# Kernel tuning notes

Measured on AMD Instinct MI355X. Metric: run time of the kernel, lower is better.

## Reference

```python
"""Two layers of a hybrid streaming encoder trunk (parallel head groups, Hymba-style), run for
two request groups that share the same parameters.

Layer (sandwich norm):
  h   = RMSNorm_pre(x)
  P   = h @ w_in   -> [q|k|v (3*512) | z (512) | b (4) | a (4) | B (512) | C (512) | H (512)]
  group A (gated DeltaNet, 4 heads x 128): causal depthwise conv(4) + SiLU on q/k/v, L2-norm q,k,
          beta = sigmoid(b), log-decay g = -exp(A_log) * softplus(a + dt_bias),
          S_t = exp(g_t) (I - beta_t k_t k_t^T) S_{t-1} + beta_t k_t v_t^T,  o_t = S_t^T q_t,
          o = RMSNorm_head(o) * SiLU(z)
  group B (short gated conv, 512 channels): y = B * causal_dwconv3(C * H)
  x   = x + RMSNorm_post(concat(o, y) @ w_o)
  x   = x + RMSNorm_post2(SwiGLU(RMSNorm_pre2(x)))

Inputs:
  x_prompt       (BATCH, SEQ, D_MODEL)          first SEQ frames of new streams (no history)
  x_sample       (DEC_BATCH, DEC_SEQ, D_MODEL)  next frames of running streams
  cache_gdn_conv (DEPTH, DEC_BATCH, 3, 1536)    last 3 pre-conv q/k/v rows
  state_gdn      (DEPTH, DEC_BATCH, 4, 128, 128) gated-delta state S [d_k, d_v]
  cache_sc_conv  (DEPTH, DEC_BATCH, 2, 512)     last 2 pre-conv (C*H) rows
  followed by the per-layer weights stacked on a leading DEPTH axis.

Output tuple:
  (y_prompt (BATCH, SEQ, D_MODEL),
   y_sample (DEC_BATCH, DEC_SEQ, D_MODEL),
   new_gdn_conv_prompt (DEPTH, BATCH, 3, 1536),
   new_state_gdn_prompt (DEPTH, BATCH, 4, 128, 128),
   new_sc_conv_prompt (DEPTH, BATCH, 2, 512),
   new_gdn_conv_sample (DEPTH, DEC_BATCH, 3, 1536),
   new_state_gdn_sample (DEPTH, DEC_BATCH, 4, 128, 128),
   new_sc_conv_sample (DEPTH, DEC_BATCH, 2, 512))
"""
import jax, jax.numpy as jnp
from jax import lax
import numpy as np

D_MODEL = 1024
BATCH = 2
SEQ = 16384
DEPTH = 2
DEC_BATCH = 16
DEC_SEQ = 16

CHUNK = 64
GDN_HEADS = 4
GDN_HEAD_DIM = 128
GDN_WIDTH = GDN_HEADS * GDN_HEAD_DIM
SC_WIDTH = D_MODEL - GDN_WIDTH
GDN_CONV = 4
SC_CONV = 3
D_FF = -(-8 * D_MODEL // (3 * 256)) * 256
EPS = 1e-6
OFF_QKV = 3 * GDN_WIDTH
OFF_Z = OFF_QKV + GDN_WIDTH
OFF_B = OFF_Z + GDN_HEADS
OFF_A = OFF_B + GDN_HEADS
OFF_SB = OFF_A + SC_WIDTH
OFF_SC = OFF_SB + SC_WIDTH
IN_DIM = OFF_SC + SC_WIDTH


def rmsnorm(x, g):
    xf = x.astype(jnp.float32)
    y = xf * lax.rsqrt(jnp.mean(xf * xf, axis=-1, keepdims=True) + EPS)
    return (y * g.astype(jnp.float32)).astype(x.dtype)


def l2norm(x):
    return x * lax.rsqrt(jnp.sum(x * x, axis=-1, keepdims=True) + EPS)


def causal_dwconv(x, prev, w):
    width = w.shape[0]
    L = x.shape[1]
    xp = jnp.concatenate([prev.astype(x.dtype), x], axis=1)
    y = xp[:, 0:L] * w[0]
    for i in range(1, width):
        y = y + xp[:, i:i + L] * w[i]
    return y, xp[:, xp.shape[1] - (width - 1):]


def gated_delta_rule(q, k, v, g, beta, S0, chunk):
    B, L, H, DK = q.shape
    DV = v.shape[-1]
    N = L // chunk

    def blk(t):
        return jnp.moveaxis(t.reshape((B, N, chunk, H) + t.shape[3:]), 3, 2)

    q, k, v, beta = blk(q), blk(k), blk(v), blk(beta)
    g = jnp.cumsum(blk(g), axis=-1)
    idx = jnp.arange(chunk)
    causal = idx[:, None] >= idx[None, :]
    strict = idx[:, None] > idx[None, :]
    decay = jnp.exp(jnp.where(causal, g[..., :, None] - g[..., None, :], -jnp.inf))
    kb = k * beta[..., None]
    A = jnp.where(strict, jnp.einsum('bnhid,bnhjd->bnhij', kb, k) * decay, 0.0)
    eye = jnp.eye(chunk, dtype=jnp.float32)
    rhs = jnp.concatenate([v * beta[..., None], kb * jnp.exp(g)[..., None]], axis=-1)
    sol = lax.linalg.triangular_solve(eye + A, rhs, left_side=True, lower=True, unit_diagonal=True)
    u, w = sol[..., :DV], sol[..., DV:]
    qk = jnp.einsum('bnhid,bnhjd->bnhij', q, k) * decay
    qg = q * jnp.exp(g)[..., None]
    g_last = g[..., -1]
    k_tail = k * jnp.exp(g_last[..., None] - g)[..., None]
    a_last = jnp.exp(g_last)

    def step(S, xs):
        qg_c, qk_c, u_c, w_c, kt_c, al_c = xs
        v_new = u_c - jnp.einsum('bhcd,bhde->bhce', w_c, S)
        o = jnp.einsum('bhcd,bhde->bhce', qg_c, S) + jnp.einsum('bhij,bhje->bhie', qk_c, v_new)
        S = S * al_c[..., None, None] + jnp.einsum('bhcd,bhce->bhde', kt_c, v_new)
        return S, o

    xs = tuple(jnp.moveaxis(t, 1, 0) for t in (qg, qk, u, w, k_tail, a_last))
    S, o = lax.scan(step, S0.astype(jnp.float32), xs)
    o = o.transpose(1, 0, 3, 2, 4).reshape(B, L, H, DV)
    return o, S


def hybrid_layer(x, conv_prev, S0, sc_prev, norm_mix_pre, w_in, conv_qkv_w, a_log, dt_bias,
                 gdn_norm_w, conv_sc_w, w_o, norm_mix_post, norm_ffn_pre, w_gate, w_up, w_down,
                 norm_ffn_post):
    B, L, _ = x.shape
    chunk = min(CHUNK, L)
    h = rmsnorm(x, norm_mix_pre)
    P = h @ w_in
    qkv_in = P[..., :OFF_QKV]
    z = P[..., OFF_QKV:OFF_Z]
    b_raw = P[..., OFF_Z:OFF_B].astype(jnp.float32)
    a_raw = P[..., OFF_B:OFF_A].astype(jnp.float32)
    sc_b = P[..., OFF_A:OFF_SB]
    sc_c = P[..., OFF_SB:OFF_SC]
    sc_h = P[..., OFF_SC:]

    qkv, conv_new = causal_dwconv(qkv_in, conv_prev, conv_qkv_w)
    qkv = jax.nn.silu(qkv.astype(jnp.float32))
    q = l2norm(qkv[..., :GDN_WIDTH].reshape(B, L, GDN_HEADS, GDN_HEAD_DIM)) * (GDN_HEAD_DIM ** -0.5)
    k = l2norm(qkv[..., GDN_WIDTH:2 * GDN_WIDTH].reshape(B, L, GDN_HEADS, GDN_HEAD_DIM))
    v = qkv[..., 2 * GDN_WIDTH:].reshape(B, L, GDN_HEADS, GDN_HEAD_DIM)
    beta = jax.nn.sigmoid(b_raw)
    g = -jnp.exp(a_log.astype(jnp.float32)) * jax.nn.softplus(a_raw + dt_bias.astype(jnp.float32))
    o, S_new = gated_delta_rule(q, k, v, g, beta, S0, chunk)
    zf = z.astype(jnp.float32).reshape(B, L, GDN_HEADS, GDN_HEAD_DIM)
    o = (rmsnorm(o, gdn_norm_w) * jax.nn.silu(zf)).reshape(B, L, GDN_WIDTH).astype(x.dtype)

    sc_y, sc_new = causal_dwconv(sc_c * sc_h, sc_prev, conv_sc_w)
    sc_out = sc_b * sc_y

    mix = jnp.concatenate([o, sc_out.astype(x.dtype)], axis=-1) @ w_o
    x = x + rmsnorm(mix, norm_mix_post)

    h = rmsnorm(x, norm_ffn_pre)
    f = (jax.nn.silu(h @ w_gate) * (h @ w_up)) @ w_down
    x = x + rmsnorm(f, norm_ffn_post)
    return x, conv_new, S_new, sc_new


def setup_inputs(seed: int = 0) -> dict:
    key = jax.random.key(seed)
    ks = jax.random.split(key, 24)
    f32 = jnp.float32

    def nrm(k, shape, scale):
        return jax.random.normal(k, shape, f32) * scale

    def gain(k, shape):
        return 1.0 + 0.02 * jax.random.normal(k, shape, f32)

    dt = jnp.exp(jax.random.uniform(ks[9], (DEPTH, GDN_HEADS), f32, np.log(1e-3), np.log(1e-1)))
    return {
        'x_prompt': nrm(ks[0], (BATCH, SEQ, D_MODEL), 1.0),
        'x_sample': nrm(ks[1], (DEC_BATCH, DEC_SEQ, D_MODEL), 1.0),
        'cache_gdn_conv': nrm(ks[2], (DEPTH, DEC_BATCH, GDN_CONV - 1, 3 * GDN_WIDTH), 1.0),
        'state_gdn': nrm(ks[3], (DEPTH, DEC_BATCH, GDN_HEADS, GDN_HEAD_DIM, GDN_HEAD_DIM), 0.05),
        'cache_sc_conv': nrm(ks[4], (DEPTH, DEC_BATCH, SC_CONV - 1, SC_WIDTH), 1.0),
        'norm_mix_pre': gain(ks[5], (DEPTH, D_MODEL)),
        'w_in': nrm(ks[6], (DEPTH, D_MODEL, IN_DIM), D_MODEL ** -0.5),
        'conv_qkv_w': nrm(ks[7], (DEPTH, GDN_CONV, 3 * GDN_WIDTH), GDN_CONV ** -0.5),
        'a_log': jnp.log(jax.random.uniform(ks[8], (DEPTH, GDN_HEADS), f32, 1.0, 16.0)),
        'dt_bias': dt + jnp.log(-jnp.expm1(-dt)),
        'gdn_norm_w': gain(ks[10], (DEPTH, GDN_HEAD_DIM)),
        'conv_sc_w': nrm(ks[11], (DEPTH, SC_CONV, SC_WIDTH), SC_CONV ** -0.5),
        'w_o': nrm(ks[12], (DEPTH, D_MODEL, D_MODEL), D_MODEL ** -0.5),
        'norm_mix_post': gain(ks[13], (DEPTH, D_MODEL)),
        'norm_ffn_pre': gain(ks[14], (DEPTH, D_MODEL)),
        'w_gate': nrm(ks[15], (DEPTH, D_MODEL, D_FF), D_MODEL ** -0.5),
        'w_up': nrm(ks[16], (DEPTH, D_MODEL, D_FF), D_MODEL ** -0.5),
        'w_down': nrm(ks[17], (DEPTH, D_FF, D_MODEL), D_FF ** -0.5),
        'norm_ffn_post': gain(ks[18], (DEPTH, D_MODEL)),
    }


def reference(x_prompt, x_sample, cache_gdn_conv, state_gdn, cache_sc_conv, norm_mix_pre, w_in,
              conv_qkv_w, a_log, dt_bias, gdn_norm_w, conv_sc_w, w_o, norm_mix_post, norm_ffn_pre,
              w_gate, w_up, w_down, norm_ffn_post):
    params = (norm_mix_pre, w_in, conv_qkv_w, a_log, dt_bias, gdn_norm_w, conv_sc_w, w_o,
              norm_mix_post, norm_ffn_pre, w_gate, w_up, w_down, norm_ffn_post)

    def run(x, conv0, s0, sc0):
        convs, states, scs = [], [], []
        for l in range(DEPTH):
            x, c, s, sc = hybrid_layer(x, conv0[l], s0[l], sc0[l], *[p[l] for p in params])
            convs.append(c)
            states.append(s)
            scs.append(sc)
        return x, jnp.stack(convs), jnp.stack(states), jnp.stack(scs)

    Bp = x_prompt.shape[0]
    zc = jnp.zeros((DEPTH, Bp, GDN_CONV - 1, 3 * GDN_WIDTH), x_prompt.dtype)
    zs = jnp.zeros((DEPTH, Bp, GDN_HEADS, GDN_HEAD_DIM, GDN_HEAD_DIM), jnp.float32)
    zsc = jnp.zeros((DEPTH, Bp, SC_CONV - 1, SC_WIDTH), x_prompt.dtype)
    y_prompt, conv_p, state_p, sc_p = run(x_prompt, zc, zs, zsc)
    y_sample, conv_s, state_s, sc_s = run(x_sample, cache_gdn_conv, state_gdn, cache_sc_conv)
    return (y_prompt, y_sample, conv_p, state_p, sc_p, conv_s, state_s, sc_s)
```

## Files before the change

### kernel.hip

```cpp
#include <hip/hip_runtime.h>
#include <hip/hip_cooperative_groups.h>
#include <cstdio>
namespace cg = cooperative_groups;

#define LAS __attribute__((address_space(3)))
typedef unsigned short bf16_t;
typedef short bf16x8 __attribute__((ext_vector_type(8)));
typedef float f32x4 __attribute__((ext_vector_type(4)));
typedef float f32x2 __attribute__((ext_vector_type(2)));
typedef unsigned u32x4 __attribute__((ext_vector_type(4)));
typedef unsigned u32x2 __attribute__((ext_vector_type(2)));
typedef __bf16 bf16v2 __attribute__((ext_vector_type(2)));
#define DI __device__ __forceinline__
DI int tid_fresh() { int t = threadIdx.x; asm volatile("" : "+v"(t)); return t; }
DI int bid_fresh() { int b = blockIdx.x; asm volatile("" : "+s"(b)); return b; }
DI unsigned char* ws_fresh(unsigned char* w) { asm volatile("" : "+s"(w)); return w; }

constexpr int DM = 1024, TT = 33024, TP = 32768, DFF = 2816, INDIM = 3592;
constexpr int NCHH = 2112;
constexpr int LDS_BYTES = 147456;

constexpr size_t SZ_WIN = (size_t)3584 * 1024 * 2, SZ_WO = (size_t)1024 * 1024 * 2, SZ_WGU = (size_t)5632 * 1024 * 2, SZ_WD = (size_t)1024 * 2816 * 2;
constexpr size_t OFF_WIN = 0;
constexpr size_t OFF_WO = OFF_WIN + 2 * SZ_WIN;
// ... 225 lines not shown
                bf16_t* rowp = base + (size_t)row * ldc + col0;
#pragma unroll
                for (int bj = 0; bj < 2; ++bj) {
                    const f32x4 v0 = acc[ai][bj][m][0], v1 = acc[ai][bj][m][1];
                    u32x4 w; w.x = pk_bf16(v0[0], v0[1]); w.y = pk_bf16(v0[2], v0[3]); w.z = pk_bf16(v1[0], v1[1]); w.w = pk_bf16(v1[2], v1[3]);
                    *(u32x4*)(rowp + bj * 128) = w;
                }
            }
    }
};
struct EpiRawSplit {
    bf16_t* C; float* racc;
    DI void operator()(const AccT& acc, const Unit& u, int wr, int wc, int fr, int fq) const {
        const int row0 = u.pm * 256 + wr * 64 + fr, col0 = u.pn * 256 + wc * 32 + 8 * fq;
        if (u.pm < 128) {
#pragma unroll
            for (int ai = 0; ai < 2; ++ai)
#pragma unroll
                for (int m = 0; m < 4; ++m) {
                    bf16_t* rowp = C + (size_t)(row0 + ai * 128 + m * 16) * 1024 + col0;
#pragma unroll
                    for (int bj = 0; bj < 2; ++bj) {
                        const f32x4 v0 = acc[ai][bj][m][0], v1 = acc[ai][bj][m][1];
                        u32x4 w; w.x = pk_bf16(v0[0], v0[1]); w.y = pk_bf16(v0[2], v0[3]); w.z = pk_bf16(v1[0], v1[1]); w.w = pk_bf16(v1[2], v1[3]);
                        *(u32x4*)(rowp + bj * 128) = w;
                    }
                }
        } else {
#pragma unroll
            for (int ai = 0; ai < 2; ++ai)
#pragma unroll
                for (int m = 0; m < 4; ++m) {
                    float* rowp = racc + (size_t)(u.kofs >> 9) * 262144 + (size_t)(row0 - TP + ai * 128 + m * 16) * 1024 + col0;
#pragma unroll
                    for (int bj = 0; bj < 2; ++bj) { *(f32x4*)(rowp + bj * 128) = acc[ai][bj][m][0]; *(f32x4*)(rowp + bj * 128 + 4) = acc[ai][bj][m][1]; }
                }
        }
    }
};
struct EpiGU {
    const float* rstd; bf16_t* act;
    DI void operator()(const AccT& acc, const Unit& u, int wr, int wc, int fr, int fq) const {
        const int row0 = u.pm * 256 + wr * 64 + fr, col0 = u.pn * 128 + wc * 32 + 8 * fq;
#pragma unroll
        for (int ai = 0; ai < 2; ++ai)
#pragma unroll
            for (int m = 0; m < 4; ++m) {
                const int row = row0 + ai * 128 + m * 16;
                float o[8];
#pragma unroll
                for (int n = 0; n < 2; ++n)
#pragma unroll
                    for (int i = 0; i < 4; ++i) { const float gv = acc[ai][0][m][n][i], uv = acc[ai][1][m][n][i]; o[n * 4 + i] = gv * __builtin_amdgcn_rcpf(1.f + __expf(-gv)) * uv; }
                u32x4 w; w.x = pk_bf16(o[0], o[1]); w.y = pk_bf16(o[2], o[3]); w.z = pk_bf16(o[4], o[5]); w.w = pk_bf16(o[6], o[7]);
                *(u32x4*)(act + (size_t)row * DFF + col0) = w;
            }
    }
};

DI void wtile(const float* src, int ld, int k0, int n0, const float* gain, bf16_t* dst, int K, int nd0, unsigned char* smem) {
    bf16_t* tl = (bf16_t*)smem;
    const int tid = tid_fresh();
    {
        const int kk = tid >> 2, cs = (tid & 3) * 16;
        const float gsc = gain ? gain[k0 + kk] : 1.f;
        const float* sp = src + (size_t)(k0 + kk) * ld + n0 + cs;
        f32x4 v[4];
#pragma unroll
        for (int q = 0; q < 4; ++q) v[q] = *(const f32x4*)(sp + 4 * q);
#pragma unroll
        for (int q = 0; q < 4; ++q)
#pragma unroll
            for (int i = 0; i < 4; ++i) tl[(cs + 4 * q + i) * 136 + kk] = f2bf(v[q][i] * gsc);
    }
    __syncthreads();
    {
        const int n = tid >> 3, ks = (tid & 7) * 16;
        const u32x4 v0 = *(const u32x4*)(tl + n * 136 + ks), v1 = *(const u32x4*)(tl + n * 136 + ks + 8);
        bf16_t* dp = dst + (size_t)(nd0 + n) * K + k0 + ks;
        *(u32x4*)dp = v0; *(u32x4*)(dp + 8) = v1;
    }
    __syncthreads();
}
DI void phase_weights(const Params& p, unsigned char* smem, int jb, int je, int cfirst) {
    constexpr int PER = 448 + 128 + 704 + 352;
    const int bid = bid_fresh();
    if (bid < cfirst) return;
    for (int j = jb + bid - cfirst; j < je; j += (int)gridDim.x - cfirst) {
        const int l = j / PER; int r = j % PER;
        if (r < 448) {
            const int kt = r / 56, nt = r % 56, nd0 = nt * 64, n0 = nd0 < 2048 ? nd0 : nd0 + 8;
            wtile(p.w_in + (size_t)l * 1024 * INDIM, INDIM, kt * 128, n0, p.n_mix_pre + l * 1024, (bf16_t*)(ws_fresh(p.ws) + OFF_WIN + l * SZ_WIN), 1024, nd0, smem);
        } else if (r < 448 + 128) {
            r -= 448; const int kt = r / 16, nt = r % 16;
            wtile(p.w_o + (size_t)l * 1024 * 1024, 1024, kt * 128, nt * 64, nullptr, (bf16_t*)(ws_fresh(p.ws) + OFF_WO + l * SZ_WO), 1024, nt * 64, smem);
        } else if (r < 448 + 128 + 704) {
            r -= 448 + 128; const int kt = r / 88, nt = r % 88, nd0 = nt * 64, pp = nd0 / 256, s = (nd0 % 256) / 128, jj = nd0 % 128;
            const float* src = (s ? p.w_up : p.w_gate) + (size_t)l * 1024 * DFF;
            wtile(src, DFF, kt * 128, pp * 128 + jj, p.n_ffn_pre + l * 1024, (bf16_t*)(ws_fresh(p.ws) + OFF_WGU + l * SZ_WGU), 1024, nd0, smem);
        } else {
            r -= 448 + 128 + 704; const int kt = r / 16, nt = r % 16;
            wtile(p.w_down + (size_t)l * DFF * 1024, 1024, kt * 128, nt * 64, nullptr, (bf16_t*)(ws_fresh(p.ws) + OFF_WD + l * SZ_WD), DFF, nt * 64, smem);
        }
    }
}

template <int MODE>
DI void row_phase(const Params& p, int layer, int lnext, unsigned char* smem) {
    const int tid = tid_fresh(), wid = tid >> 6, lane = tid & 63, bid = bid_fresh();
    float* wl = (float*)smem;
    if (MODE == 0 || MODE == 2) {
        for (int i = tid; i < 8192; i += 512) {
            const int k = i >> 3, j = i & 7;
            wl[j * 1024 + k] = p.n_mix_pre[lnext * 1024 + k] * p.w_in[((size_t)lnext * 1024 + k) * INDIM + 2048 + j];
        }
        __syncthreads();
    }
    const bf16_t* raw = (const bf16_t*)(ws_fresh(p.ws) + OFF_RAW);
    bf16_t* xa = (bf16_t*)(ws_fresh(p.ws) + OFF_XB);
    float* rstd = (float*)(ws_fresh(p.ws) + OFF_RSTD);
    const float* gain = MODE == 1 ? p.n_mix_post + layer * 1024 : p.n_ffn_post + layer * 1024;
    f32x4 gn[4];
    if (MODE != 0) {
#pragma unroll
        for (int hh = 0; hh < 2; ++hh) { gn[2 * hh] = *(const f32x4*)(gain + hh * 512 + lane * 8); gn[2 * hh + 1] = *(const f32x4*)(gain + hh * 512 + lane * 8 + 4); }
    }
    constexpr int NR = 2;
    const int gw = bid * 8 + wid, nw = gridDim.x * 8;
    for (int rb = gw * NR; rb < TT; rb += nw * NR) {
        f32x4 x[NR][4];
        u32x4 rw[NR][2];
#pragma unroll
        for (int q = 0; q < NR; ++q) {
            const int r = rb + q;
            if (MODE == 0) {
                const float* res = r < TP ? p.xp + (size_t)r * 1024 : p.xs + (size_t)(r - TP) * 1024;
#pragma unroll
                for (int hh = 0; hh < 2; ++hh) { x[q][2 * hh] = *(const f32x4*)(res + hh * 512 + lane * 8); x[q][2 * hh + 1] = *(const f32x4*)(res + hh * 512 + lane * 8 + 4); }
            } else {
#pragma unroll
                for (int hh = 0; hh < 2; ++hh) {
                    const u32x4 v = *(const u32x4*)(xa + (size_t)r * 1024 + hh * 512 + lane * 8);
                    const float inv = 1.f / rstd[r];
                    x[q][2 * hh] = (f32x4){__uint_as_float(v.x << 16), __uint_as_float(v.x & 0xffff0000u), __uint_as_float(v.y << 16), __uint_as_float(v.y & 0xffff0000u)} * inv;
                    x[q][2 * hh + 1] = (f32x4){__uint_as_float(v.z << 16), __uint_as_float(v.z & 0xffff0000u), __uint_as_float(v.w << 16), __uint_as_float(v.w & 0xffff0000u)} * inv;
                    rw[q][hh] = __builtin_nontemporal_load((const u32x4*)(raw + (size_t)r * 1024 + hh * 512 + lane * 8));
                }
            }
        }
#pragma unroll
        for (int q = 0; q < NR; ++q) {
            const int r = rb + q;
            if (MODE != 0) {
                f32x4 f[4];
                if (rb >= TP) {
                    const float* ra = (const float*)(ws_fresh(p.ws) + OFF_PZ) + (size_t)(r - TP) * 1024 + lane * 8;
#pragma unroll
                    for (int i = 0; i < 4; ++i) f[i] = (f32x4){0.f, 0.f, 0.f, 0.f};
                    constexpr int NKC = MODE == 1 ? 4 : 11;
#pragma unroll 4
                    for (int kc = 0; kc < NKC; ++kc) {
                        const float* rk = ra + (size_t)kc * 262144;
                        const f32x4 t0 = *(const f32x4*)rk, t1 = *(const f32x4*)(rk + 4), t2 = *(const f32x4*)(rk + 512), t3 = *(const f32x4*)(rk + 516);
                        f[0] += t0; f[1] += t1; f[2] += t2; f[3] += t3;
                    }
                } else {
#pragma unroll
                    for (int hh = 0; hh < 2; ++hh) {
                        const u32x4 v = rw[q][hh];
                        f[2 * hh] = (f32x4){__uint_as_float(v.x << 16), __uint_as_float(v.x & 0xffff0000u), __uint_as_float(v.y << 16), __uint_as_float(v.y & 0xffff0000u)};
                        f[2 * hh + 1] = (f32x4){__uint_as_float(v.z << 16), __uint_as_float(v.z & 0xffff0000u), __uint_as_float(v.w << 16), __uint_as_float(v.w & 0xffff0000u)};
// ... 369 lines not shown
                for (int e = 0; e < 4; ++e) WL[(mt * 16 + 4 * g + e) * KNS + widb * 16 + n] = f2bf(wo[mt][e]);
        }
        __syncthreads();
        write_frags_rowmajor(WL, KNS, 4, 16, nullptr, frr, (unsigned)FR_W, tidb, 512);
        pending_c = c;
    }
    asm volatile("s_waitcnt vmcnt(0)" ::: "memory");
    __syncthreads();
    if (pending_c >= 0 && tid == 0) __hip_atomic_fetch_add(readyc + pending_c, 1u, __ATOMIC_RELAXED, __HIP_MEMORY_SCOPE_AGENT);
}

DI void scan_task(const Params& p, int layer, int u0, int nsteps, const float* s0, float* sout, int s, int lane) {
    const int g = lane >> 4, n = lane & 15;
    f32x4 S[8];
#pragma unroll
    for (int mt = 0; mt < 8; ++mt)
#pragma unroll
        for (int e = 0; e < 4; ++e) S[mt][e] = s0 ? s0[(size_t)(mt * 16 + 4 * g + e) * 128 + s * 16 + n] : 0.f;
    const float* alA = (const float*)(ws_fresh(p.ws) + OFF_AL);
    for (int st = 0; st < nsteps; ++st) {
        const int u = u0 + st * 4;
        const unsigned char* frb = ws_fresh(p.ws) + OFF_FR + (size_t)u * FR_STRIDE;
        const u32x4* wf = (const u32x4*)(frb + FR_W) + lane;
        const u32x4* kf = (const u32x4*)(frb + FR_KT) + lane;
        const u32x4* uf = (const u32x4*)(frb + FR_U + (size_t)(s * 64 + lane) * 32);
        bf16x8 Sb[4];
#pragma unroll
        for (int ks = 0; ks < 4; ++ks) Sb[ks] = pack8(S[2 * ks], S[2 * ks + 1]);
        u32x4* sfr = (u32x4*)(sv_home(p, u) + (size_t)s * 4096) + lane;
#pragma unroll
        for (int ks = 0; ks < 4; ++ks) sfr[ks * 64] = __builtin_bit_cast(u32x4, Sb[ks]);
        const u32x4 u0v = uf[0], u1v = uf[1];
        f32x4 vn[4];
#pragma unroll
        for (int mt = 0; mt < 4; ++mt) {
            f32x4 acc = {0.f, 0.f, 0.f, 0.f};
#pragma unroll
            for (int ks = 0; ks < 4; ++ks) acc = MFMA16(__builtin_bit_cast(bf16x8, wf[(mt * 4 + ks) * 64]), Sb[ks], acc);
            const unsigned lo = mt == 0 ? u0v.x : mt == 1 ? u0v.z : mt == 2 ? u1v.x : u1v.z;
            const unsigned hi = mt == 0 ? u0v.y : mt == 1 ? u0v.w : mt == 2 ? u1v.y : u1v.w;
            vn[mt][0] = __uint_as_float(lo << 16) - acc[0]; vn[mt][1] = __uint_as_float(lo & 0xffff0000u) - acc[1];
            vn[mt][2] = __uint_as_float(hi << 16) - acc[2]; vn[mt][3] = __uint_as_float(hi & 0xffff0000u) - acc[3];
        }
        bf16x8 Vb[2];
        Vb[0] = pack8(vn[0], vn[1]); Vb[1] = pack8(vn[2], vn[3]);
        u32x4* vfr = (u32x4*)(sv_home(p, u) + 32768 + (size_t)s * 2048) + lane;
        vfr[0] = __builtin_bit_cast(u32x4, Vb[0]); vfr[64] = __builtin_bit_cast(u32x4, Vb[1]);
        const float al = alA[u];
#pragma unroll
        for (int mt = 0; mt < 8; ++mt) {
            S[mt] *= al;
#pragma unroll
            for (int ks = 0; ks < 2; ++ks) S[mt] = MFMA16(__builtin_bit_cast(bf16x8, kf[(mt * 2 + ks) * 64]), Vb[ks], S[mt]);
        }
    }
#pragma unroll
    for (int mt = 0; mt < 8; ++mt)
#pragma unroll
        for (int e = 0; e < 4; ++e) sout[(size_t)(mt * 16 + 4 * g + e) * 128 + s * 16 + n] = S[mt][e];
}
constexpr int SC_SLOT = 35840, SC_D = 3;
DI void scan_prompt(const Params& p, int layer, LAS unsigned char* lds, int tid, int b) {
    const int wid = __builtin_amdgcn_readfirstlane(tid >> 6), lane = tid & 63, g = lane >> 4, n = lane & 15;
    const int xcd = b & 7, s = b >> 3, bb = xcd >> 2, h = xcd & 3;
    const int u0 = (bb * 256) * 4 + h;
    const unsigned char* fr0 = ws_fresh(p.ws) + OFF_FR + (size_t)u0 * FR_STRIDE;
    const size_t stepB = 4 * FR_STRIDE;
    unsigned* readyc = (unsigned*)(ws_fresh(p.ws) + OFF_FLAG) + layer * 528 + bb * 256;
#define SC_ISSUE(st, slot) do { const unsigned char* _f = fr0 + (size_t)(st) * stepB; \
        _Pragma("unroll") for (int _i = 0; _i < 6; ++_i) { const int _q = (wid - 2) * 6 + _i; if (_q < 35) { \
            const unsigned char* _src = _q < 32 ? _f + _q * 1024 + lane * 16 : _q < 34 ? _f + FR_U + (size_t)(s * 64 + lane) * 32 + (_q - 32) * 16 : _f + FR_META + lane * 16; \
            __builtin_amdgcn_global_load_lds((const unsigned*)_src, (LAS unsigned*)(lds + (slot) * SC_SLOT + _q * 1024), 16, 0, 0); } } } while (0)
    f32x4 S[8];
#pragma unroll
    for (int mt = 0; mt < 8; ++mt) S[mt] = (f32x4){0.f, 0.f, 0.f, 0.f};
    if (wid == 1) { wait_counts8(readyc, 0, 255, lane, 4u); wait_counts8(readyc, 3, 255, lane, 4u); }
    asm volatile("" ::: "memory");
    __builtin_amdgcn_s_barrier();
    asm volatile("" ::: "memory");
    if (wid >= 2) {
#pragma unroll
        for (int st = 0; st < SC_D; ++st) SC_ISSUE(st, st);
    }
    for (int st = 0; st < 256; ++st) {
        if (wid == 1) { if ((st & 7) == 0 && st > 0) wait_counts8(readyc, st + SC_D, 255, lane, 4u); }
        else if (wid == 7) asm volatile("s_waitcnt vmcnt(10)" ::: "memory");
        else if (wid >= 2) asm volatile("s_waitcnt vmcnt(12)" ::: "memory");
        asm volatile("" ::: "memory");
        __builtin_amdgcn_s_barrier();
        asm volatile("" ::: "memory");
        if (wid >= 2) {
            const int nx = st + SC_D < 256 ? st + SC_D : 255;
            SC_ISSUE(nx, (st + SC_D) & 3);
        } else if (wid == 0) {
            const int u = u0 + st * 4;
            LAS const unsigned char* sb = lds + (st & 3) * SC_SLOT + lane * 16;
            unsigned char* svh = sv_home(p, u);
            bf16x8 Sb[4];
#pragma unroll
            for (int ks = 0; ks < 4; ++ks) Sb[ks] = pack8(S[2 * ks], S[2 * ks + 1]);
            const u32x4 u0v = *(LAS const u32x4*)(sb + 32768), u1v = *(LAS const u32x4*)(sb + 33792);
            const float al = *(LAS const float*)(lds + (st & 3) * SC_SLOT + 34816);
            bf16x8 wfr[16], kfr[16];
#pragma unroll
            for (int f = 0; f < 16; ++f) wfr[f] = *(LAS const bf16x8*)(sb + f * 1024);
#pragma unroll
            for (int f = 0; f < 16; ++f) kfr[f] = *(LAS const bf16x8*)(sb + 16384 + f * 1024);
            u32x4* sfr = (u32x4*)(svh + (size_t)s * 4096) + lane;
#pragma unroll
            for (int ks = 0; ks < 4; ++ks) sfr[ks * 64] = __builtin_bit_cast(u32x4, Sb[ks]);
            __builtin_amdgcn_sched_barrier(0);
            f32x4 vn[4];
#pragma unroll
            for (int mt = 0; mt < 4; ++mt) vn[mt] = (f32x4){0.f, 0.f, 0.f, 0.f};
#pragma unroll
            for (int ks = 0; ks < 4; ++ks)
#pragma unroll
                for (int mt = 0; mt < 4; ++mt) vn[mt] = MFMA16(wfr[mt * 4 + ks], Sb[ks], vn[mt]);
#pragma unroll
            for (int mt = 0; mt < 4; ++mt) {
                const unsigned lo = mt == 0 ? u0v.x : mt == 1 ? u0v.z : mt == 2 ? u1v.x : u1v.z;
                const unsigned hi = mt == 0 ? u0v.y : mt == 1 ? u0v.w : mt == 2 ? u1v.y : u1v.w;
                vn[mt][0] = __uint_as_float(lo << 16) - vn[mt][0]; vn[mt][1] = __uint_as_float(lo & 0xffff0000u) - vn[mt][1];
                vn[mt][2] = __uint_as_float(hi << 16) - vn[mt][2]; vn[mt][3] = __uint_as_float(hi & 0xffff0000u) - vn[mt][3];
            }
            bf16x8 Vb[2];
            Vb[0] = pack8(vn[0], vn[1]); Vb[1] = pack8(vn[2], vn[3]);
            u32x4* vfr = (u32x4*)(svh + 32768 + (size_t)s * 2048) + lane;
            vfr[0] = __builtin_bit_cast(u32x4, Vb[0]); vfr[64] = __builtin_bit_cast(u32x4, Vb[1]);
#pragma unroll
            for (int mt = 0; mt < 8; ++mt) S[mt] *= al;
#pragma unroll
            for (int ks = 0; ks < 2; ++ks)
#pragma unroll
                for (int mt = 0; mt < 8; ++mt) S[mt] = MFMA16(kfr[mt * 2 + ks], Vb[ks], S[mt]);
        }
    }
    if (wid >= 2) asm volatile("s_waitcnt vmcnt(0)" ::: "memory");
    else if (wid == 0) {
        float* sout = p.out + O_STP + ((size_t)(layer * 2 + bb) * 4 + h) * 16384;
#pragma unroll
        for (int mt = 0; mt < 8; ++mt)
#pragma unroll
            for (int e = 0; e < 4; ++e) sout[(size_t)(mt * 16 + 4 * g + e) * 128 + s * 16 + n] = S[mt][e];
    }
#undef SC_ISSUE
}
DI void phase_chunk_scan(const Params& p, int layer, unsigned char* smem, LAS unsigned char* lds) {
    const int b = bid_fresh();
    if (b < 64) {
        scan_prompt(p, layer, lds, tid_fresh(), b);
    } else {
        phase_chunk(p, layer, smem, 64, (int)gridDim.x - 64);
        const int tid = tid_fresh(), wid = tid >> 6, lane = tid & 63;
        unsigned* readyc = (unsigned*)(ws_fresh(p.ws) + OFF_FLAG) + layer * 528;
        for (int t = (b - 64) * 8 + wid; t < 512; t += (gridDim.x - 64) * 8) {
            const int sb = t >> 5, h = (t >> 3) & 3, s = t & 7;
            wait_count(readyc + 512 + sb, 4u);
            scan_task(p, layer, (512 + sb) * 4 + h, 1, p.state0 + ((size_t)(layer * 16 + sb) * 4 + h) * 16384,
                      p.out + O_STS + ((size_t)(layer * 16 + sb) * 4 + h) * 16384, s, lane);
        }
    }
}

DI void phase_out(const Params& p, int layer) {
    const int tid = tid_fresh(), wid = tid >> 6, lane = tid & 63, g = lane >> 4, n = lane & 15, bid = bid_fresh();
    const bf16_t* pz = (const bf16_t*)(ws_fresh(p.ws) + OFF_PZ);
    bf16_t* mixin = (bf16_t*)(p.out + O_Y);
    f32x4 gwv[8];
#pragma unroll
    for (int s = 0; s < 8; ++s) gwv[s] = *(const f32x4*)(p.gdn_nw + layer * 128 + s * 16 + 4 * g);
    for (int t = bid * 8 + wid; t < 4096 + 64; t += gridDim.x * 8) {
        int u, mt0; bool two;
        if (t < 4096) { u = t >> 1; mt0 = (t & 1) * 2; two = true; } else { u = 2048 + (t - 4096); mt0 = 0; two = false; }
        const int c = u >> 2, h = u & 3;
        int row0, nvalid;
        if (c < 512) { row0 = (c >> 8) * 16384 + (c & 255) * 64; nvalid = 64; } else { row0 = TP + (c - 512) * 16; nvalid = 16; }
        const unsigned char* frb = ws_fresh(p.ws) + OFF_FR + (size_t)u * FR_STRIDE;
        const u32x4* qgf = (const u32x4*)(frb + FR_QG) + lane;
        const u32x4* qkf = (const u32x4*)(frb + FR_QK) + lane;
        const unsigned char* svh = sv_home(p, u);
        const u32x4* sfr = (const u32x4*)svh + lane;
        const u32x4* vfr = (const u32x4*)(svh + 32768) + lane;
        u32x2 zv[2][8];
#pragma unroll
        for (int q = 0; q < 2; ++q) {
            const int r = (mt0 + q) * 16 + n;
            const size_t grow = (size_t)(row0 + ((r < nvalid && (q == 0 || two)) ? r : 0));
            const bf16_t* zr = pz + grow * 512 + h * 128 + 4 * g;
#pragma unroll
            for (int s = 0; s < 8; ++s) zv[q][s] = *(const u32x2*)(zr + s * 16);
        }
        bf16x8 qg[2][4], qk[2][2];
#pragma unroll
        for (int q = 0; q < 2; ++q) {
            const int mt = two ? mt0 + q : 0;
#pragma unroll
            for (int ks = 0; ks < 4; ++ks) qg[q][ks] = __builtin_bit_cast(bf16x8, qgf[(mt * 4 + ks) * 64]);
#pragma unroll
            for (int ks = 0; ks < 2; ++ks) qk[q][ks] = __builtin_bit_cast(bf16x8, qkf[(mt * 2 + ks) * 64]);
        }
        f32x4 o[2][8];
#pragma unroll
        for (int s = 0; s < 8; ++s) {
            bf16x8 sb[4], vb[2];
#pragma unroll
            for (int ks = 0; ks < 4; ++ks) sb[ks] = __builtin_bit_cast(bf16x8, sfr[(s * 4 + ks) * 64]);
#pragma unroll
            for (int ks = 0; ks < 2; ++ks) vb[ks] = __builtin_bit_cast(bf16x8, vfr[(s * 2 + ks) * 64]);
#pragma unroll
            for (int q = 0; q < 2; ++q) {
                f32x4 acc = {0.f, 0.f, 0.f, 0.f};
#pragma unroll
                for (int ks = 0; ks < 4; ++ks) acc = MFMA16(sb[ks], qg[q][ks], acc);
// ... 15 lines not shown
#pragma unroll
                for (int s = 0; s < 8; ++s) {
                    const float z0 = __uint_as_float(zv[q][s].x << 16), z1 = __uint_as_float(zv[q][s].x & 0xffff0000u), z2 = __uint_as_float(zv[q][s].y << 16), z3 = __uint_as_float(zv[q][s].y & 0xffff0000u);
                    const f32x4 ov = o[q][s] * rs * gwv[s];
                    u32x2 w; w.x = pk_bf16(ov[0] * silu_fast(z0), ov[1] * silu_fast(z1)); w.y = pk_bf16(ov[2] * silu_fast(z2), ov[3] * silu_fast(z3));
                    *(u32x2*)(mr + s * 16) = w;
                }
            }
        }
    }
}

#define XB_TMO      128
#define XB_XCNT(j)  (256  + 64 * (j))
#define XB_XSUB(j)  (1280 + 64 * (j))
#define XB_XGEN(j)  (2304 + 64 * (j))
#define XB_TOP      3328
#define XB_TOPGEN   3392
#define XCD_BAR_WORDS 3456
#define XB_SPIN_CAP (1u << 20)
DI unsigned xb_ld(unsigned* p)              { return __hip_atomic_load(p, __ATOMIC_RELAXED, __HIP_MEMORY_SCOPE_AGENT); }
DI unsigned xb_add(unsigned* p, unsigned v) { return __hip_atomic_fetch_add(p, v, __ATOMIC_RELAXED, __HIP_MEMORY_SCOPE_AGENT); }
DI unsigned xb_xcc_id() { return (unsigned)__builtin_amdgcn_s_getreg((3 << 11) | 20) & 0xFu; }
#define XB_SPIN(cond, bar) do { unsigned _sp = 0; while (cond) { __builtin_amdgcn_s_sleep(1); \
    if ((++_sp & 255u) == 0u) { if (xb_ld(&(bar)[XB_TMO])) break; if (_sp > XB_SPIN_CAP) { atomicAdd(&(bar)[XB_TMO], 1u); break; } } } } while (0)
struct XcdBarrier { unsigned* bar; unsigned x; volatile LAS unsigned* st; };
DI XcdBarrier xcd_barrier_post(unsigned* bar, volatile LAS unsigned* st) {
    XcdBarrier b; b.bar = bar; b.x = xb_xcc_id(); b.st = st;
    if (threadIdx.x == 0) (void)xb_add(&bar[XB_XCNT(b.x)], 1u);
    return b;
}
DI void xcd_barrier_complete(unsigned* bar, unsigned x, unsigned& nloc, unsigned& nx) {
    const unsigned G = gridDim.x * gridDim.y * gridDim.z;
    unsigned sum, cnt, mine, sp = 0u;
    for (;;) {
        sum = 0u; cnt = 0u; mine = 0u;
#pragma unroll
        for (unsigned j = 0; j < 16; ++j) { const unsigned c = xb_ld(&bar[XB_XCNT(j)]); sum += c; cnt += (c > 0u) ? 1u : 0u; mine = (j == x) ? c : mine; }
        if (sum == G) break;
        __builtin_amdgcn_s_sleep(1);
        if ((++sp & 255u) == 0u) { if (xb_ld(&bar[XB_TMO])) break; if (sp > XB_SPIN_CAP) { atomicAdd(&bar[XB_TMO], 1u); break; } }
    }
    nloc = mine > 0u ? mine : 1u; nx = cnt > 0u ? cnt : 1u;
}
DI void xcd_barrier(const XcdBarrier& b) {
    asm volatile("s_waitcnt vmcnt(0)" ::: "memory");
    __syncthreads();
    if (threadIdx.x == 0) {
        unsigned* bar = b.bar;
        asm volatile("" : "+s"(bar));
        __builtin_amdgcn_s_waitcnt(0);
        unsigned nloc = b.st[0], nx = b.st[1];
        if (nloc == 0u) { xcd_barrier_complete(bar, b.x, nloc, nx); b.st[0] = nloc; b.st[1] = nx; }
        const unsigned old = xb_add(&bar[XB_XSUB(b.x)], 1u);
        const unsigned gen = old / nloc;
        if (old + 1u == (gen + 1u) * nloc) {
            __builtin_amdgcn_fence(__ATOMIC_RELEASE, "agent");
            asm volatile("s_waitcnt vmcnt(0)" ::: "memory");
            const unsigned og = xb_add(&bar[XB_TOP], 1u);
            const unsigned tg = og / nx;
            if (og + 1u == (tg + 1u) * nx) xb_add(&bar[XB_TOPGEN], 1u);
            else XB_SPIN(xb_ld(&bar[XB_TOPGEN]) == tg, bar);
            __builtin_amdgcn_fence(__ATOMIC_ACQUIRE, "agent");
            xb_add(&bar[XB_XGEN(b.x)], 1u);
            asm volatile("s_waitcnt vmcnt(0)" ::: "memory");
        } else {
            XB_SPIN(xb_ld(&bar[XB_XGEN(b.x)]) == gen, bar);
            __builtin_amdgcn_fence(__ATOMIC_ACQUIRE, "agent");
            asm volatile("s_waitcnt vmcnt(0)" ::: "memory");
        }
    }
    __syncthreads();
}

__global__ void __launch_bounds__(512) mega(Params p) {
    extern __shared__ __attribute__((aligned(16))) unsigned char smem[];
    cg::grid_group grid = cg::this_grid();
    LAS unsigned char* lds = (LAS unsigned char*)smem;
    volatile LAS unsigned* xst = (volatile LAS unsigned*)(lds + LDS_BYTES - 16);
    if (threadIdx.x == 0) { xst[0] = 0u; xst[1] = 0u; }
    __syncthreads();
    const XcdBarrier xb = xcd_barrier_post((unsigned*)(ws_fresh(p.ws) + OFF_BAR), xst);

    phase_weights(p, smem, 0, 448, 0);
    row_phase<0>(p, 0, 0, smem);
    if (p.ws == nullptr) grid.sync();
    xcd_barrier(xb);
    for (int l = 0; l < 2; ++l) {
        {
            pg8::Gemm g{(const bf16_t*)(ws_fresh(p.ws) + OFF_XB), (const bf16_t*)(ws_fresh(p.ws) + OFF_WIN + l * SZ_WIN), TT, 3584, 1024};
            pg8::StaticOrder S; S.init(TT, 3584, 1024, gridDim.x, bid_fresh());
            EpiG1 e{(const float*)(ws_fresh(p.ws) + OFF_RSTD), (bf16_t*)(ws_fresh(p.ws) + OFF_PQKV), (bf16_t*)(ws_fresh(p.ws) + OFF_PSC), (bf16_t*)(ws_fresh(p.ws) + OFF_PZ)};
            pg8::gemm_phase(lds, g, S, e);
            if (l == 0) phase_weights(p, smem, 448, 1632, 14);
        }
        xcd_barrier(xb);
        phase_chunk_scan(p, l, smem, lds);
        xcd_barrier(xb);
        phase_out(p, l);
        xcd_barrier(xb);
        {
            pg8::Gemm g{(const bf16_t*)(p.out + O_Y), (const bf16_t*)(ws_fresh(p.ws) + OFF_WO + l * SZ_WO), TT, 1024, 1024};
            pg8::SplitOrder S; S.init(1024, 1024, gridDim.x, bid_fresh());
            EpiRawSplit e{(bf16_t*)(ws_fresh(p.ws) + OFF_RAW), (float*)(ws_fresh(p.ws) + OFF_PZ)};
            pg8::gemm_phase(lds, g, S, e);
        }
        xcd_barrier(xb);
        row_phase<1>(p, l, 0, smem);
        xcd_barrier(xb);
        {
            pg8::Gemm g{(const bf16_t*)(ws_fresh(p.ws) + OFF_XB), (const bf16_t*)(ws_fresh(p.ws) + OFF_WGU + l * SZ_WGU), TT, 5632, 1024};
            pg8::StaticOrder S; S.init(TT, 5632, 1024, gridDim.x, bid_fresh());
            EpiGU e{(const float*)(ws_fresh(p.ws) + OFF_RSTD), (bf16_t*)(ws_fresh(p.ws) + OFF_ACT)};
            pg8::gemm_phase(lds, g, S, e);
            if (l == 0) phase_weights(p, smem, 1632, 3264, 22);
        }
        xcd_barrier(xb);
        {
            pg8::Gemm g{(const bf16_t*)(ws_fresh(p.ws) + OFF_ACT), (const bf16_t*)(ws_fresh(p.ws) + OFF_WD + l * SZ_WD), TT, 1024, DFF};
            pg8::SplitOrder S; S.init(1024, DFF, gridDim.x, bid_fresh());
            EpiRawSplit e{(bf16_t*)(ws_fresh(p.ws) + OFF_RAW), (float*)(ws_fresh(p.ws) + OFF_PZ)};
            pg8::gemm_phase(lds, g, S, e);
        }
        xcd_barrier(xb);
        if (l == 0) { row_phase<2>(p, 0, 1, smem); xcd_barrier(xb); }
        else row_phase<3>(p, 1, 0, smem);
    }
}

extern "C" void kernel_launch(void* const* d_in, const int* in_sizes, int n_in, void* d_out, int out_size, void* d_ws, size_t ws_size,
                              hipStream_t stream) {
    static int grid_blocks = 0;
    if (!grid_blocks) {
        int dev = 0, cus = 0, per_cu = 0;
        hipGetDevice(&dev);
        hipDeviceGetAttribute(&cus, hipDeviceAttributeMultiprocessorCount, dev);
        hipFuncSetAttribute((const void*)mega, hipFuncAttributeMaxDynamicSharedMemorySize, LDS_BYTES);
        hipOccupancyMaxActiveBlocksPerMultiprocessor(&per_cu, mega, 512, LDS_BYTES);
        if (per_cu > 1) per_cu = 1;
        grid_blocks = cus * per_cu;
        if (grid_blocks < 128) { fprintf(stderr, "unexpected occupancy: cus=%d per_cu=%d\n", cus, per_cu); }
    }
    if (ws_size < WS_NEED) { fprintf(stderr, "workspace too small: %zu < %zu\n", ws_size, (size_t)WS_NEED); return; }
    Params p{};
    const float* const* in = (const float* const*)d_in;
    p.xp = in[0]; p.xs = in[1]; p.cache_conv = in[2]; p.state0 = in[3]; p.cache_sc = in[4]; p.n_mix_pre = in[5]; p.w_in = in[6];
    p.conv_w = in[7]; p.a_log = in[8]; p.dt_bias = in[9]; p.gdn_nw = in[10]; p.conv_sc_w = in[11]; p.w_o = in[12]; p.n_mix_post = in[13];
    p.n_ffn_pre = in[14]; p.w_gate = in[15]; p.w_up = in[16]; p.w_down = in[17]; p.n_ffn_post = in[18];
    p.out = (float*)d_out; p.ws = (unsigned char*)d_ws;
    hipMemsetAsync((unsigned char*)d_ws + OFF_BAR, 0, 32768, stream);
    void* args[] = {&p};
    hipError_t e = hipLaunchCooperativeKernel((const void*)mega, dim3(grid_blocks), dim3(512), args, LDS_BYTES, stream);
    if (e != hipSuccess) fprintf(stderr, "cooperative launch failed: %s (grid %d)\n", hipGetErrorString(e), grid_blocks);
}
```

Before: 2.485 ms.

## Prefetch next-step scan operands and convert all weights upfront

Reworks the sequential state-scan loop so wave 0 no longer waits on the loader-wave barrier at the top of each step. Instead it reads the next step's W/u/alpha fragments from LDS right after its own barrier, overlapping those reads with the state update. The loader waves run one step ahead with a peeled first iteration. Separately, all weight conversion now happens in one upfront phase rather than being interleaved into the layer-0 GEMM phases. This removes the staggered scheduling but puts the whole conversion on the critical path before the first GEMM.

```diff
diff --git a/kernel.hip b/kernel.hip
--- a/kernel.hip
+++ b/kernel.hip
@@ -331,11 +331,10 @@
     }
     __syncthreads();
 }
-DI void phase_weights(const Params& p, unsigned char* smem, int jb, int je, int cfirst) {
+DI void phase_weights(const Params& p, unsigned char* smem) {
     constexpr int PER = 448 + 128 + 704 + 352;
     const int bid = bid_fresh();
-    if (bid < cfirst) return;
-    for (int j = jb + bid - cfirst; j < je; j += (int)gridDim.x - cfirst) {
+    for (int j = bid; j < 2 * PER; j += gridDim.x) {
         const int l = j / PER; int r = j % PER;
         if (r < 448) {
             const int kt = r / 56, nt = r % 56, nd0 = nt * 64, n0 = nd0 < 2048 ? nd0 : nd0 + 8;
@@ -871,41 +870,50 @@
 #pragma unroll
         for (int st = 0; st < SC_D; ++st) SC_ISSUE(st, st);
     }
+    if (wid == 7) asm volatile("s_waitcnt vmcnt(10)" ::: "memory");
+    else if (wid >= 2) asm volatile("s_waitcnt vmcnt(12)" ::: "memory");
+    asm volatile("" ::: "memory");
+    __builtin_amdgcn_s_barrier();
+    asm volatile("" ::: "memory");
+    if (wid >= 2) SC_ISSUE(SC_D, SC_D & 3);
+    bf16x8 wfr[16]; u32x4 u0v = {0u, 0u, 0u, 0u}, u1v = {0u, 0u, 0u, 0u}; float al = 0.f;
+    if (wid == 0) {
+        LAS const unsigned char* sb = lds + lane * 16;
+        u0v = *(LAS const u32x4*)(sb + 32768); u1v = *(LAS const u32x4*)(sb + 33792); al = *(LAS const float*)(lds + 34816);
+#pragma unroll
+        for (int f = 0; f < 16; ++f) wfr[f] = *(LAS const bf16x8*)(sb + f * 1024);
+    }
     for (int st = 0; st < 256; ++st) {
-        if (wid == 1) { if ((st & 7) == 0 && st > 0) wait_counts8(readyc, st + SC_D, 255, lane, 4u); }
-        else if (wid == 7) asm volatile("s_waitcnt vmcnt(10)" ::: "memory");
-        else if (wid >= 2) asm volatile("s_waitcnt vmcnt(12)" ::: "memory");
-        asm volatile("" ::: "memory");
-        __builtin_amdgcn_s_barrier();
-        asm volatile("" ::: "memory");
-        if (wid >= 2) {
-            const int nx = st + SC_D < 256 ? st + SC_D : 255;
-            SC_ISSUE(nx, (st + SC_D) & 3);
-        } else if (wid == 0) {
+        const int k = st + 1;
+        if (wid != 0) {
+            if (wid == 1) { if ((k & 7) == 0 && k + SC_D < 256) wait_counts8(readyc, k + SC_D, 255, lane, 4u); }
+            else if (wid == 7) asm volatile("s_waitcnt vmcnt(10)" ::: "memory");
+            else asm volatile("s_waitcnt vmcnt(12)" ::: "memory");
+            asm volatile("" ::: "memory");
+            __builtin_amdgcn_s_barrier();
+            asm volatile("" ::: "memory");
+            if (wid >= 2) { const int nx = k + SC_D < 256 ? k + SC_D : 255; SC_ISSUE(nx, (k + SC_D) & 3); }
+        } else {
             const int u = u0 + st * 4;
             LAS const unsigned char* sb = lds + (st & 3) * SC_SLOT + lane * 16;
             unsigned char* svh = sv_home(p, u);
             bf16x8 Sb[4];
 #pragma unroll
             for (int ks = 0; ks < 4; ++ks) Sb[ks] = pack8(S[2 * ks], S[2 * ks + 1]);
-            const u32x4 u0v = *(LAS const u32x4*)(sb + 32768), u1v = *(LAS const u32x4*)(sb + 33792);
-            const float al = *(LAS const float*)(lds + (st & 3) * SC_SLOT + 34816);
-            bf16x8 wfr[16], kfr[16];
-#pragma unroll
-            for (int f = 0; f < 16; ++f) wfr[f] = *(LAS const bf16x8*)(sb + f * 1024);
+            u32x4* sfr = (u32x4*)(svh + (size_t)s * 4096) + lane;
+#pragma unroll
+            for (int ks = 0; ks < 4; ++ks) sfr[ks * 64] = __builtin_bit_cast(u32x4, Sb[ks]);
+            f32x4 vn[4];
+#pragma unroll
+            for (int mt = 0; mt < 4; ++mt) vn[mt] = (f32x4){0.f, 0.f, 0.f, 0.f};
+#pragma unroll
+            for (int ks = 0; ks < 4; ++ks)
+#pragma unroll
+                for (int mt = 0; mt < 4; ++mt) vn[mt] = MFMA16(wfr[mt * 4 + ks], Sb[ks], vn[mt]);
+            __builtin_amdgcn_sched_barrier(0);
+            bf16x8 kfr[16];
 #pragma unroll
             for (int f = 0; f < 16; ++f) kfr[f] = *(LAS const bf16x8*)(sb + 16384 + f * 1024);
-            u32x4* sfr = (u32x4*)(svh + (size_t)s * 4096) + lane;
-#pragma unroll
-            for (int ks = 0; ks < 4; ++ks) sfr[ks * 64] = __builtin_bit_cast(u32x4, Sb[ks]);
-            __builtin_amdgcn_sched_barrier(0);
-            f32x4 vn[4];
-#pragma unroll
-            for (int mt = 0; mt < 4; ++mt) vn[mt] = (f32x4){0.f, 0.f, 0.f, 0.f};
-#pragma unroll
-            for (int ks = 0; ks < 4; ++ks)
-#pragma unroll
-                for (int mt = 0; mt < 4; ++mt) vn[mt] = MFMA16(wfr[mt * 4 + ks], Sb[ks], vn[mt]);
 #pragma unroll
             for (int mt = 0; mt < 4; ++mt) {
                 const unsigned lo = mt == 0 ? u0v.x : mt == 1 ? u0v.z : mt == 2 ? u1v.x : u1v.z;
@@ -917,8 +925,21 @@
             Vb[0] = pack8(vn[0], vn[1]); Vb[1] = pack8(vn[2], vn[3]);
             u32x4* vfr = (u32x4*)(svh + 32768 + (size_t)s * 2048) + lane;
             vfr[0] = __builtin_bit_cast(u32x4, Vb[0]); vfr[64] = __builtin_bit_cast(u32x4, Vb[1]);
-#pragma unroll
-            for (int mt = 0; mt < 8; ++mt) S[mt] *= al;
+            const float alc = al;
+            asm volatile("s_waitcnt lgkmcnt(0)" ::: "memory");
+            __builtin_amdgcn_sched_barrier(0);
+            __builtin_amdgcn_s_barrier();
+            asm volatile("" ::: "memory");
+            __builtin_amdgcn_sched_barrier(0);
+            if (k < 256) {
+                LAS const unsigned char* sn = lds + (k & 3) * SC_SLOT + lane * 16;
+                u0v = *(LAS const u32x4*)(sn + 32768); u1v = *(LAS const u32x4*)(sn + 33792); al = *(LAS const float*)(lds + (k & 3) * SC_SLOT + 34816);
+#pragma unroll
+                for (int f = 0; f < 16; ++f) wfr[f] = *(LAS const bf16x8*)(sn + f * 1024);
+            }
+            __builtin_amdgcn_sched_barrier(0);
+#pragma unroll
+            for (int mt = 0; mt < 8; ++mt) S[mt] *= alc;
 #pragma unroll
             for (int ks = 0; ks < 2; ++ks)
 #pragma unroll
@@ -1100,7 +1121,7 @@
     __syncthreads();
     const XcdBarrier xb = xcd_barrier_post((unsigned*)(ws_fresh(p.ws) + OFF_BAR), xst);
 
-    phase_weights(p, smem, 0, 448, 0);
+    phase_weights(p, smem);
     row_phase<0>(p, 0, 0, smem);
     if (p.ws == nullptr) grid.sync();
     xcd_barrier(xb);
@@ -1110,7 +1131,6 @@
             pg8::StaticOrder S; S.init(TT, 3584, 1024, gridDim.x, bid_fresh());
             EpiG1 e{(const float*)(ws_fresh(p.ws) + OFF_RSTD), (bf16_t*)(ws_fresh(p.ws) + OFF_PQKV), (bf16_t*)(ws_fresh(p.ws) + OFF_PSC), (bf16_t*)(ws_fresh(p.ws) + OFF_PZ)};
             pg8::gemm_phase(lds, g, S, e);
-            if (l == 0) phase_weights(p, smem, 448, 1632, 14);
         }
         xcd_barrier(xb);
         phase_chunk_scan(p, l, smem, lds);
@@ -1131,7 +1151,6 @@
             pg8::StaticOrder S; S.init(TT, 5632, 1024, gridDim.x, bid_fresh());
             EpiGU e{(const float*)(ws_fresh(p.ws) + OFF_RSTD), (bf16_t*)(ws_fresh(p.ws) + OFF_ACT)};
             pg8::gemm_phase(lds, g, S, e);
-            if (l == 0) phase_weights(p, smem, 1632, 3264, 22);
         }
         xcd_barrier(xb);
         {
```

New measurement: 2.449 ms. About the same (-1.4%).
